# Kernel tuning notes

Measured on AMD Instinct MI355X. Metric: run time of the kernel, lower is better.

The kernel has to match this reference:

```python
"""One layer of a hybrid decoder trunk with parallel head groups (Hymba-style).

The mixing width (D_MIX = D_MODEL) is split into two head groups that read the
same pre-RMSNormed input through ONE combined input projection:
  group A: DSA-style sparse softmax attention. A lightweight token indexer
           I[t,s] = sum_h w[t,h] * relu(q_idx[t,h] . k_idx[s]) selects the top-k
           causal keys per query (k = min(256, L/4)); the selected keys/values are
           gathered and attended with QK-norm and a T5 relative-position bias.
  group B: stick-breaking attention (no softmax, no positional encoding),
           strictly causal, computed in log space, swept in 128-query blocks.
Each group output is multiplied by its own SiLU gate (Mamba-block widening),
the groups are concatenated and mapped back by ONE output projection, and added
to the residual stream.

Inputs:  x (BATCH, SEQ, D_MODEL) float32 plus per-layer parameters and the
         T5 bias table shared by all layers.
Output:  (BATCH, SEQ, D_MODEL) float32.
"""
import math
import jax, jax.numpy as jnp
from jax import lax
import numpy as np

D_MODEL = 1024
BATCH = 8
SEQ = 2048
DEPTH = 1

D_MIX = D_MODEL
HEAD_DIM = 64
D_A = D_MIX // 2
D_B = D_MIX - D_A
N_HEADS_A = D_A // HEAD_DIM
N_HEADS_B = D_B // HEAD_DIM
IDX_HEADS = 16
IDX_DIM = 64
TOPK_MAX = 256
NUM_BUCKETS = 32
MAX_DISTANCE = 128
Q_BLOCK = 128
SPARSE_Q_BLOCK = 64
RMS_EPS = 1e-6
IDX_SCALE = (IDX_HEADS * IDX_DIM) ** -0.5

SPLIT_SIZES = (
    D_A, D_A, D_A, D_A,
    IDX_HEADS * IDX_DIM, IDX_DIM, IDX_HEADS,
    D_B, D_B, D_B, D_B,
)
D_IN_PROJ = sum(SPLIT_SIZES)


def rms_norm(x, gain):
    xf = x.astype(jnp.float32)
    y = xf * lax.rsqrt(jnp.mean(xf * xf, axis=-1, keepdims=True) + RMS_EPS)
    return (y * gain.astype(jnp.float32)).astype(x.dtype)


def split_columns(a):
    offsets = np.cumsum(SPLIT_SIZES)[:-1].tolist()
    return jnp.split(a, offsets, axis=-1)


def t5_bucket(dist):
    """Causal (unidirectional) T5 bucket of a non-negative distance t - s."""
    max_exact = NUM_BUCKETS // 2
    d = jnp.maximum(dist, 0)
    d_f = jnp.maximum(d, 1).astype(jnp.float32)
    large = max_exact + (jnp.log(d_f / max_exact) / math.log(MAX_DISTANCE / max_exact)
                         * (NUM_BUCKETS - max_exact)).astype(jnp.int32)
    large = jnp.minimum(large, NUM_BUCKETS - 1)
    return jnp.where(d < max_exact, d, large)


def to_blocks(a, block):
    b, l = a.shape[0], a.shape[1]
    return jnp.moveaxis(a.reshape(b, l // block, block, *a.shape[2:]), 1, 0)


def from_blocks(a):
    a = jnp.moveaxis(a, 0, 1)
    return a.reshape(a.shape[0], a.shape[1] * a.shape[2], *a.shape[3:])


def dsa_sparse_attention(q, k, v, q_idx, k_idx, w_idx, rel_bias):
    """q, k, v: (B, L, H, dh) with q, k already QK-normed.
    q_idx: (B, L, IDX_HEADS, IDX_DIM); k_idx: (B, L, IDX_DIM); w_idx: (B, L, IDX_HEADS).
    rel_bias: (NUM_BUCKETS, H). Returns (B, L, H, dh)."""
    b, l, h, dh = q.shape
    topk = min(TOPK_MAX, l // 4)
    nb = l // SPARSE_Q_BLOCK
    key_pos = jnp.arange(l, dtype=jnp.int32)
    scale = dh ** -0.5
    gather = jax.vmap(lambda src, idx: src[idx])

    def block(args):
        qb, qib, wb, t0 = args
        t = t0 + jnp.arange(SPARSE_Q_BLOCK, dtype=jnp.int32)
        causal = key_pos[None, :] <= t[:, None]
        dots = jnp.einsum('btid,bsd->btis', qib, k_idx).astype(jnp.float32)
        score = jnp.einsum('bti,btis->bts', wb.astype(jnp.float32) * IDX_SCALE,
                           jax.nn.relu(dots))
        score = jnp.where(causal[None], score, -jnp.inf)
        _, sel = lax.top_k(score, topk)
        valid = sel <= t[None, :, None]
        k_sel = gather(k, sel)
        v_sel = gather(v, sel)
        logits = jnp.einsum('bthd,btkhd->bthk', qb, k_sel).astype(jnp.float32) * scale
        bias = rel_bias[t5_bucket(t[None, :, None] - sel)]
        logits = logits + jnp.moveaxis(bias.astype(jnp.float32), -1, 2)
        logits = jnp.where(valid[:, :, None, :], logits, -jnp.inf)
        p = jax.nn.softmax(logits, axis=-1)
        return jnp.einsum('bthk,btkhd->bthd', p.astype(v.dtype), v_sel)

    starts = jnp.arange(nb, dtype=jnp.int32) * SPARSE_Q_BLOCK
    out = lax.map(block, (to_blocks(q, SPARSE_Q_BLOCK), to_blocks(q_idx, SPARSE_Q_BLOCK),
                          to_blocks(w_idx, SPARSE_Q_BLOCK), starts))
    return from_blocks(out)


def stick_breaking_attention(q, k, v):
    """q, k, v: (B, L, H, dh). A[t,s] = beta[t,s] * prod_{s<j<t} (1 - beta[t,j]),
    beta = sigmoid(q.k / sqrt(dh)), strictly causal. Returns (B, L, H, dh)."""
    b, l, h, dh = q.shape
    nb = l // Q_BLOCK
    key_pos = jnp.arange(l, dtype=jnp.int32)
    scale = dh ** -0.5

    def block(args):
        qb, t0 = args
        t = t0 + jnp.arange(Q_BLOCK, dtype=jnp.int32)
        strict = key_pos[None, :] < t[:, None]
        z = jnp.einsum('bthd,bshd->bhts', qb, k).astype(jnp.float32) * scale
        log_beta = jax.nn.log_sigmoid(z)
        log_one_minus = jnp.where(strict, jax.nn.log_sigmoid(-z), 0.0)
        suffix = lax.cumsum(log_one_minus, axis=3, reverse=True) - log_one_minus
        a = jnp.where(strict, jnp.exp(log_beta + suffix), 0.0)
        return jnp.einsum('bhts,bshd->bthd', a.astype(v.dtype), v)

    starts = jnp.arange(nb, dtype=jnp.int32) * Q_BLOCK
    out = lax.map(block, (to_blocks(q, Q_BLOCK), starts))
    return from_blocks(out)


def setup_inputs(seed: int = 0) -> dict:
    key = jax.random.key(seed)
    ks = jax.random.split(key, 8)
    x = jax.random.normal(ks[0], (BATCH, SEQ, D_MODEL), jnp.float32)
    norm_gain = 1.0 + 0.05 * jax.random.normal(ks[1], (DEPTH, D_MODEL), jnp.float32)
    w_in = jax.random.normal(ks[2], (DEPTH, D_MODEL, D_IN_PROJ), jnp.float32) * D_MODEL ** -0.5
    q_norm_gain = 1.0 + 0.05 * jax.random.normal(ks[3], (DEPTH, HEAD_DIM), jnp.float32)
    k_norm_gain = 1.0 + 0.05 * jax.random.normal(ks[4], (DEPTH, HEAD_DIM), jnp.float32)
    rel_bias = 0.5 * jax.random.normal(ks[5], (NUM_BUCKETS, N_HEADS_A), jnp.float32)
    w_out = jax.random.normal(ks[6], (DEPTH, D_MIX, D_MODEL), jnp.float32) * D_MIX ** -0.5
    return {"x": x, "norm_gain": norm_gain, "w_in": w_in, "q_norm_gain": q_norm_gain,
            "k_norm_gain": k_norm_gain, "rel_bias": rel_bias, "w_out": w_out}


def reference(x, norm_gain, w_in, q_norm_gain, k_norm_gain, rel_bias, w_out):
    b, l, _ = x.shape
    for layer in range(DEPTH):
        h = rms_norm(x, norm_gain[layer])
        proj = jnp.einsum('bld,dp->blp', h, w_in[layer])
        q_a, k_a, v_a, g_a, q_i, k_i, w_i, q_b, k_b, v_b, g_b = split_columns(proj)
        q_a = rms_norm(q_a.reshape(b, l, N_HEADS_A, HEAD_DIM), q_norm_gain[layer])
        k_a = rms_norm(k_a.reshape(b, l, N_HEADS_A, HEAD_DIM), k_norm_gain[layer])
        v_a = v_a.reshape(b, l, N_HEADS_A, HEAD_DIM)
        q_i = q_i.reshape(b, l, IDX_HEADS, IDX_DIM)
        o_a = dsa_sparse_attention(q_a, k_a, v_a, q_i, k_i, w_i, rel_bias)
        o_a = o_a.reshape(b, l, D_A) * jax.nn.silu(g_a)
        o_b = stick_breaking_attention(q_b.reshape(b, l, N_HEADS_B, HEAD_DIM),
                                       k_b.reshape(b, l, N_HEADS_B, HEAD_DIM),
                                       v_b.reshape(b, l, N_HEADS_B, HEAD_DIM))
        o_b = o_b.reshape(b, l, D_B) * jax.nn.silu(g_b)
        mixed = jnp.concatenate([o_a, o_b], axis=-1)
        x = x + jnp.einsum('blm,md->bld', mixed, w_out[layer])
    return x
```

## Files before the change

### kernel.hip

```cpp
#include <hip/hip_runtime.h>
#include <stdint.h>

typedef _Float16 h16;

constexpr int NB = 8, SEQ = 2048, DM = 1024, MTOK = NB * SEQ;
constexpr int NPROJ = 5200;
constexpr float LOG2E = 1.4426950408889634f;
constexpr float QSCALE = 0.125f * LOG2E;
constexpr float IDXS = 0.03125f;
constexpr float RMS_EPS = 1e-6f;
constexpr int TOPK = 256;
constexpr int C_QA = 0, C_KA = 512, C_VA = 1024, C_GA = 1536, C_QI = 2048, C_KI = 3072, C_WI = 3136, C_QB = 3152, C_KB = 3664, C_VB = 4176, C_GB = 4688;

constexpr size_t MiB = 1u << 20;
constexpr size_t WS_CTL = 0, WS_HN = 1 * MiB, WS_W1T = 33 * MiB, WS_W2T = 44 * MiB;
constexpr size_t WS_QA = 46 * MiB, WS_KA = 62 * MiB, WS_VA = 78 * MiB, WS_GA = 94 * MiB, WS_QI = 110 * MiB, WS_KI = 142 * MiB, WS_WI = 144 * MiB;
constexpr size_t WS_QB = 145 * MiB, WS_KB = 161 * MiB, WS_VB = 177 * MiB, WS_GB = 193 * MiB, WS_MASK = 209 * MiB, WS_MIX = WS_HN, WS_FREE = 213 * MiB;

__device__ const unsigned char T5_BUCKET[128] = {0, 1, 2, 3, 4, 5, 6, 7, 8, 9, 10, 11, 12, 13, 14, 15, 16, 16, 16, 17, 17, 18, 18, 18, 19, 19, 19, 20, 20, 20, 20, 21, 21, 21, 21, 22, 22, 22, 22, 22, 23, 23, 23, 23, 23, 23, 24, 24, 24, 24, 24, 24, 25, 25, 25, 25, 25, 25, 25, 26, 26, 26, 26, 26, 26, 26, 26, 27, 27, 27, 27, 27, 27, 27, 27, 27, 27, 28, 28, 28, 28, 28, 28, 28, 28, 28, 28, 29, 29, 29, 29, 29, 29, 29, 29, 29, 29, 29, 29, 30, 30, 30, 30, 30, 30, 30, 30, 30, 30, 30, 30, 30, 30, 31, 31, 31, 31, 31, 31, 31, 31, 31, 31, 31, 31, 31, 31, 31};

__device__ __forceinline__ float wave_sum(float v) {
#pragma unroll
    for (int o = 1; o < 64; o <<= 1) v += __shfl_xor(v, o);
    return v;
}
__device__ __forceinline__ unsigned fkey(float f) { const unsigned u = __float_as_uint(f); return (u & 0x80000000u) ? ~u : (u | 0x80000000u); }
#define LAS __attribute__((address_space(3)))
typedef _Float16 h16x8 __attribute__((ext_vector_type(8)));
typedef _Float16 h16x4 __attribute__((ext_vector_type(4)));
typedef _Float16 h16x2 __attribute__((ext_vector_type(2)));
typedef float f32x2 __attribute__((ext_vector_type(2)));
typedef float f32x4 __attribute__((ext_vector_type(4)));
typedef float f32x16 __attribute__((ext_vector_type(16)));
typedef unsigned u32x4 __attribute__((ext_vector_type(4)));
typedef unsigned u32x2 __attribute__((ext_vector_type(2)));
typedef short s16x4 __attribute__((ext_vector_type(4)));

constexpr int NTHR = 512, NWAVE = 8;
constexpr int N1PAD = 5120;
constexpr int W3ROW = 5120;
constexpr int LDS_BYTES = 147456;

struct Params {
    const float *x, *norm_gain, *w_in, *qg, *kg, *rel_bias, *w_out;
    float* out; unsigned char* ws; int use_cg, pad;
};

__device__ __forceinline__ int opaque_tid() { int t = threadIdx.x; asm volatile("" : "+v"(t)); return t; }
typedef __bf16 bf16x2_t __attribute__((ext_vector_type(2)));
__device__ __forceinline__ unsigned pk2b(float lo, float hi) { f32x2 v = {lo, hi}; bf16x2_t b = __builtin_convertvector(v, bf16x2_t); return __builtin_bit_cast(unsigned, b); }
__device__ __forceinline__ unsigned pk2h(float lo, float hi) { f32x2 v = {lo, hi}; h16x2 h = __builtin_convertvector(v, h16x2); return __builtin_bit_cast(unsigned, h); }

__host__ __device__ __forceinline__ int phys_of_logical(int lt) { const int wc = lt >> 6, bj = (lt >> 5) & 1, fq = (lt >> 3) & 3, n = (lt >> 2) & 1, reg = lt & 3; return 128 * bj + 32 * wc + 16 * n + 4 * fq + reg; }
__host__ __device__ __forceinline__ int phys_of_logical2(int lt) { const int wc = lt >> 6, bj = (lt >> 5) & 1, n = (lt >> 4) & 1, fq = (lt >> 2) & 3, reg = lt & 3; return 128 * bj + 32 * wc + 16 * n + 4 * fq + reg; }
__host__ __device__ __forceinline__ int w1_row_of_col(int c) {
    int pn, lt;
    if (c < 3072) { pn = c >> 8; lt = c & 255; } else if (c < 3152) { return W3ROW + (c - 3072); } else { const int cc = c - 3152; pn = 12 + (cc >> 8); lt = cc & 255; }
    return 256 * pn + phys_of_logical(lt);
}

namespace pg8 {
constexpr int BM = 256, BK = 64, HALF = 128, HTB = HALF * BK * 2, STAGE_BYTES = 8 * HTB, NXCD = 8, WGM = 8;
__host__ __device__ __forceinline__ int lds_byte(int r, int c) { const int st = (r >> 4) * 2 + (c >> 5), rr = r & 15, cc = c & 31, ob = rr * 64 + cc * 2; return st * 1024 + (ob ^ (((ob >> 9) & 1) << 5)); }
__host__ __device__ __forceinline__ void stage_rc(int b, int& R, int& C) { const int st = b / 1024, sb = b % 1024, swz = sb ^ (((sb >> 9) & 1) << 5); R = (st >> 1) * 16 + swz / 64; C = (st & 1) * 32 + (swz % 64) / 2; }
struct Unit { int pm, pn; };
struct Gemm { const h16* A; const h16* Bt; int M, N, K; };
struct StaticOrder {
    int nM, nN, nwg, G, c;
    __host__ __device__ void init(int M, int N, int G_, int c_) { nM = M / BM; nN = N / BM; nwg = nM * nN; G = G_; c = c_; }
    __host__ __device__ bool next(int i, Unit& u) const {
        const long L = (long)i * G + c; if (L >= nwg) return false;
        int wgid = (int)L; { const int q = nwg / NXCD, r = nwg % NXCD, xcd = wgid % NXCD, off = wgid / NXCD; wgid = (xcd < r ? xcd * (q + 1) : r * (q + 1) + (xcd - r) * q) + off; }
        const int nig = WGM * nN, gid = wgid / nig, fm = gid * WGM, gsz = (nM - fm) < WGM ? (nM - fm) : WGM;
        u.pm = fm + ((wgid % nig) % gsz); u.pn = (wgid % nig) / gsz; return true;
    }
};
template <class Epi, class Sched, bool ALIGN_EPI = false, bool SP2 = false, int AUXA = 0>
__device__ __forceinline__ void gemm_phase(LAS unsigned char* lds, const Gemm g, const Sched& S, const Epi& E) {
    const int tid = opaque_tid(), wid = __builtin_amdgcn_readfirstlane(tid >> 6), lane = tid & 63, wr = wid >> 2, wc = wid & 3, fr = lane & 15, fq = lane >> 4;
    const int K = g.K, nt = K / BK;
    unsigned voffA[2], voffB[2];
#pragma unroll
    for (int i = 0; i < 2; ++i) { int R, C; stage_rc(tid * 16 + i * 8192, R, C); voffA[i] = (unsigned)(R * K + C) * 2u; voffB[i] = (unsigned)(R * K + C) * 2u; }
    const size_t kstep = (size_t)(BK * 2);
    const size_t hstep = (size_t)HALF * K * 2;
    const size_t tstep = 2 * hstep;
    const unsigned ldsw = (unsigned)wid * 1024u;
    const int aoff = lds_byte(wr * 64 + fr, fq * 8), boff = lds_byte(wc * 32 + fr, fq * 8);
#define PG8_SA(b, h) (((b) * 2 + (h)) * HTB)
#define PG8_SB(b, h) ((4 + (b) * 2 + (h)) * HTB)
#define PG8_STAGE(bufoff, gbase, voff) do { _Pragma("unroll") for (int _i = 0; _i < 2; ++_i) { \
        if constexpr (AUXA != 0) { if ((bufoff) < 4 * HTB) __builtin_amdgcn_global_load_lds((const unsigned*)((const char*)(gbase) + (voff)[_i]), (LAS unsigned*)(lds + (bufoff) + ldsw + _i * 8192), 16, 0, AUXA); \
                                   else __builtin_amdgcn_global_load_lds((const unsigned*)((const char*)(gbase) + (voff)[_i]), (LAS unsigned*)(lds + (bufoff) + ldsw + _i * 8192), 16, 0, 0); } \
        else __builtin_amdgcn_global_load_lds((const unsigned*)((const char*)(gbase) + (voff)[_i]), (LAS unsigned*)(lds + (bufoff) + ldsw + _i * 8192), 16, 0, 0); } } while (0)
#define PG8_LDA(dst, b, h) do { _Pragma("unroll") for (int m = 0; m < 4; ++m) _Pragma("unroll") for (int k = 0; k < 2; ++k) dst[m][k] = *(const LAS h16x8*)(lds + PG8_SA(b, h) + aoff + m * 2048 + k * 1024); } while (0)
#define PG8_LDB(dst, b, h) do { _Pragma("unroll") for (int n = 0; n < 2; ++n) _Pragma("unroll") for (int k = 0; k < 2; ++k) dst[n][k] = *(const LAS h16x8*)(lds + PG8_SB(b, h) + boff + n * 2048 + k * 1024); } while (0)
#define PG8_MMA(ai, bj, At, Bt) do { __builtin_amdgcn_s_setprio(1); _Pragma("unroll") for (int m = 0; m < 4; ++m) _Pragma("unroll") for (int n = 0; n < 2; ++n) _Pragma("unroll") for (int k = 0; k < 2; ++k) \
        acc[ai][bj][m][n] = __builtin_amdgcn_mfma_f32_16x16x32_f16(Bt[n][k], At[m][k], acc[ai][bj][m][n], 0, 0, 0); __builtin_amdgcn_s_setprio(0); } while (0)
#define PG8_WAIT_V(n) asm volatile("s_waitcnt vmcnt(" #n ")" ::: "memory")
#define PG8_WAIT_L(n) asm volatile("s_waitcnt lgkmcnt(" #n ")" ::: "memory")
#define PG8_BAR __builtin_amdgcn_s_barrier()
#define PG8_SCHED __builtin_amdgcn_sched_barrier(0)
    Unit cur, nxt; int ui = 0;
    if (!S.next(0, cur)) return;
    f32x4 acc[2][2][4][2];
#pragma unroll
    for (int a = 0; a < 2; ++a)
#pragma unroll
        for (int b = 0; b < 2; ++b)
#pragma unroll
            for (int m = 0; m < 4; ++m)
#pragma unroll
                for (int n = 0; n < 2; ++n) acc[a][b][m][n] = (f32x4){0.f, 0.f, 0.f, 0.f};
    h16x8 At[4][2], B0[2][2], B1[2][2];
    const char* cA = (const char*)g.A + (size_t)cur.pm * tstep; const char* cB = (const char*)g.Bt + (size_t)cur.pn * tstep;
    if constexpr (SP2) {
        PG8_STAGE(PG8_SB(0, 0), cB, voffB); PG8_STAGE(PG8_SB(0, 1), cB + hstep, voffB); PG8_STAGE(PG8_SA(0, 0), cA, voffA); PG8_STAGE(PG8_SA(0, 1), cA + hstep, voffA);
        if (wr == 1) PG8_BAR;
        PG8_WAIT_V(2); PG8_BAR;
        PG8_STAGE(PG8_SB(1, 0), cB + kstep, voffB); PG8_STAGE(PG8_SA(1, 0), cA + kstep, voffA); PG8_STAGE(PG8_SB(1, 1), cB + hstep + kstep, voffB);
        PG8_WAIT_V(6); PG8_BAR;
    } else {
        PG8_STAGE(PG8_SB(0, 0), cB, voffB); PG8_STAGE(PG8_SA(0, 0), cA, voffA); PG8_STAGE(PG8_SB(0, 1), cB + hstep, voffB); PG8_STAGE(PG8_SA(0, 1), cA + hstep, voffA);
        if (wr == 1) PG8_BAR;
        PG8_WAIT_V(4); PG8_BAR;
        PG8_STAGE(PG8_SB(1, 0), cB + kstep, voffB); PG8_STAGE(PG8_SA(1, 0), cA + kstep, voffA); PG8_STAGE(PG8_SB(1, 1), cB + hstep + kstep, voffB);
        PG8_WAIT_V(6); PG8_BAR;
    }
    for (;;) {
        const bool has_next = S.next(ui + 1, nxt);
        const char* nA = has_next ? (const char*)g.A + (size_t)nxt.pm * tstep : cA; const char* nB = has_next ? (const char*)g.Bt + (size_t)nxt.pn * tstep : cB;
        for (int t = 0; t < nt; t += 2) {
            const bool last = (t == nt - 2);
            const char* a1 = cA + (size_t)(t + 1) * kstep;
            const char* a2 = last ? nA : cA + (size_t)(t + 2) * kstep; const char* b2 = last ? nB : cB + (size_t)(t + 2) * kstep;
            const char* a3 = a2 + kstep; const char* b3 = b2 + kstep;
            if constexpr (SP2) {
            PG8_LDB(B0, 0, 0); PG8_LDB(B1, 0, 1); PG8_SCHED; PG8_LDA(At, 0, 0); PG8_STAGE(PG8_SA(1, 1), a1 + hstep, voffA);
            PG8_WAIT_V(8); PG8_WAIT_L(0); PG8_BAR; PG8_MMA(0, 0, At, B0); PG8_MMA(0, 1, At, B1); PG8_BAR; PG8_SCHED;
            PG8_LDA(At, 0, 1); PG8_STAGE(PG8_SB(0, 0), b2, voffB); PG8_STAGE(PG8_SB(0, 1), b2 + hstep, voffB); PG8_STAGE(PG8_SA(0, 0), a2, voffA);
            PG8_WAIT_V(8); PG8_WAIT_L(0); PG8_BAR; PG8_MMA(1, 0, At, B0); PG8_MMA(1, 1, At, B1); PG8_BAR; PG8_SCHED;
            PG8_LDB(B0, 1, 0); PG8_LDB(B1, 1, 1); PG8_SCHED; PG8_LDA(At, 1, 0); PG8_STAGE(PG8_SA(0, 1), a2 + hstep, voffA);
            PG8_WAIT_V(8); PG8_WAIT_L(0); PG8_BAR; PG8_MMA(0, 0, At, B0); PG8_MMA(0, 1, At, B1); PG8_BAR; PG8_SCHED;
            PG8_LDA(At, 1, 1); PG8_STAGE(PG8_SB(1, 0), b3, voffB); PG8_STAGE(PG8_SB(1, 1), b3 + hstep, voffB); PG8_STAGE(PG8_SA(1, 0), a3, voffA);
            PG8_WAIT_V(8); PG8_WAIT_L(0); PG8_BAR; PG8_MMA(1, 0, At, B0); PG8_MMA(1, 1, At, B1); PG8_BAR; PG8_SCHED;
            } else {
            PG8_LDB(B0, 0, 0); PG8_SCHED; PG8_LDA(At, 0, 0); PG8_STAGE(PG8_SA(1, 1), a1 + hstep, voffA);
// ... 173 lines not shown
            for (int j = 0; j < 4; ++j) { const f32x4 g = ((const f32x4*)p.norm_gain)[lane + 64 * j]; u32x2 w; w.x = pk2h(v[r][j].x * rs * g.x, v[r][j].y * rs * g.y); w.y = pk2h(v[r][j].z * rs * g.z, v[r][j].w * rs * g.w); o8[64 * j] = w; }
        }
    }
}
__device__ __forceinline__ void phase_gemm1(const Params& p, LAS unsigned char* lds, int bid, int nblk) {
    pg8::Gemm g{(const h16*)(p.ws + WS_HN), (const h16*)(p.ws + WS_W1T), MTOK, N1PAD, DM};
    pg8::StaticOrder S; S.init(MTOK, N1PAD, nblk, bid);
    EpiProj E{p.ws, p.qg, p.kg};
    pg8::gemm_phase<EpiProj, pg8::StaticOrder, true, true>(lds, g, S, E);
}

constexpr int KW_STR = 528;
__device__ __forceinline__ void phase_kiwi(const Params& p, LAS unsigned char* lds, int bid, int nblk) {
    const int tid = opaque_tid(), lane = tid & 63, wv = __builtin_amdgcn_readfirstlane(tid >> 6), r32 = lane & 31, hh = lane >> 5;
    const h16* HN = (const h16*)(p.ws + WS_HN); const h16* W3 = (const h16*)(p.ws + WS_W1T) + (size_t)W3ROW * DM;
    const int rt = wv & 1, ct = wv >> 1;
    for (int blk = bid; blk < MTOK / 64; blk += nblk) {
        const int tok0 = blk * 64;
        f32x16 acc = f32x16{};
        u32x4 stg[10];
#define KW_LOAD(KC) _Pragma("unroll") for (int i = 0; i < 10; ++i) { const int idx = tid + 512 * i; const int row = idx >> 5, ch = idx & 31; \
                const h16* src = row < 64 ? HN + (size_t)(tok0 + row) * DM + (KC) * 256 + ch * 8 : W3 + (size_t)(row - 64) * DM + (KC) * 256 + ch * 8; stg[i] = *(const u32x4*)src; }
        KW_LOAD(0)
        for (int kc = 0; kc < 4; ++kc) {
            __syncthreads();
#pragma unroll
            for (int i = 0; i < 10; ++i) { const int idx = tid + 512 * i; *(LAS u32x4*)(lds + (idx >> 5) * KW_STR + (idx & 31) * 16) = stg[i]; }
            if (kc < 3) { KW_LOAD(kc + 1) }
            asm volatile("s_waitcnt lgkmcnt(0)\n\ts_barrier" ::: "memory");
            if (ct < 3) {
                LAS const unsigned char* ap = lds + (64 + ct * 32 + r32) * KW_STR + hh * 16;
                LAS const unsigned char* bp = lds + (rt * 32 + r32) * KW_STR + hh * 16;
#pragma unroll
                for (int ks = 0; ks < 16; ++ks) acc = __builtin_amdgcn_mfma_f32_32x32x16_f16(*(LAS const h16x8*)(ap + ks * 32), *(LAS const h16x8*)(bp + ks * 32), acc, 0, 0, 0);
            }
        }
#undef KW_LOAD
        const size_t tok = (size_t)(tok0 + rt * 32 + r32);
        if (ct < 2) {
            h16* o = (h16*)(p.ws + WS_KI) + tok * 64 + ct * 32 + 4 * hh;
#pragma unroll
            for (int g = 0; g < 4; ++g) { u32x2 w; w.x = pk2h(acc[4 * g], acc[4 * g + 1]); w.y = pk2h(acc[4 * g + 2], acc[4 * g + 3]); *(u32x2*)(o + 8 * g) = w; }
        } else if (ct == 2) {
            float* o = (float*)(p.ws + WS_WI) + tok * 16 + 4 * hh;
#pragma unroll
            for (int g = 0; g < 2; ++g) *(f32x4*)(o + 8 * g) = (f32x4){acc[4 * g] * IDXS, acc[4 * g + 1] * IDXS, acc[4 * g + 2] * IDXS, acc[4 * g + 3] * IDXS};
        }
    }
}
__device__ __forceinline__ void phase_gemm2(const Params& p, LAS unsigned char* lds, int bid, int nblk) {
    pg8::Gemm g{(const h16*)(p.ws + WS_MIX), (const h16*)(p.ws + WS_W2T), MTOK, DM, DM};
    pg8::StaticOrder S; S.init(MTOK, DM, nblk, bid);
    EpiOut E{p.x, p.out};
    pg8::gemm_phase<EpiOut, pg8::StaticOrder, true, true, 16>(lds, g, S, E);
}
#define XB_TMO      128
#define XB_XCNT(j)  (256  + 64 * (j))
#define XB_XSUB(j)  (1280 + 64 * (j))
#define XB_XGEN(j)  (2304 + 64 * (j))
#define XB_TOP      3328
#define XB_TOPGEN   3392
#define XCD_BAR_WORDS 3456
#define XB_SPIN_CAP (1u << 22)
__device__ __forceinline__ unsigned xb_ld(unsigned* p)              { return __hip_atomic_load(p, __ATOMIC_RELAXED, __HIP_MEMORY_SCOPE_AGENT); }
__device__ __forceinline__ unsigned xb_add(unsigned* p, unsigned v) { return __hip_atomic_fetch_add(p, v, __ATOMIC_RELAXED, __HIP_MEMORY_SCOPE_AGENT); }
__device__ __forceinline__ unsigned xb_xcc_id() { return (unsigned)__builtin_amdgcn_s_getreg((3 << 11) | 20) & 0xFu; }
#define XB_SPIN(cond, bar) do { unsigned _sp = 0; while (cond) { __builtin_amdgcn_s_sleep(1); \
    if ((++_sp & 255u) == 0u) { if (xb_ld(&(bar)[XB_TMO])) break; if (_sp > XB_SPIN_CAP) { atomicAdd(&(bar)[XB_TMO], 1u); break; } } } } while (0)
struct XcdBarrier { unsigned* bar; unsigned x; volatile LAS unsigned* st; };
__device__ __forceinline__ XcdBarrier xcd_barrier_post(unsigned* bar, volatile LAS unsigned* st) {
    XcdBarrier b; b.bar = bar; b.x = xb_xcc_id(); b.st = st;
    if (threadIdx.x == 0) (void)xb_add(&bar[XB_XCNT(b.x)], 1u);
    return b;
}
__device__ __forceinline__ void xcd_barrier_complete(unsigned* bar, unsigned x, unsigned& nloc, unsigned& nx) {
    const unsigned G = gridDim.x * gridDim.y * gridDim.z;
    unsigned sum, cnt, mine, sp = 0u;
    for (;;) {
        sum = 0u; cnt = 0u; mine = 0u;
#pragma unroll
        for (unsigned j = 0; j < 16; ++j) { const unsigned c = xb_ld(&bar[XB_XCNT(j)]); sum += c; cnt += (c > 0u) ? 1u : 0u; mine = (j == x) ? c : mine; }
        if (sum == G) break;
        __builtin_amdgcn_s_sleep(1);
        if ((++sp & 255u) == 0u) { if (xb_ld(&bar[XB_TMO])) break; if (sp > XB_SPIN_CAP) { atomicAdd(&bar[XB_TMO], 1u); break; } }
    }
    nloc = mine > 0u ? mine : 1u; nx = cnt > 0u ? cnt : 1u;
}
template <bool REL = true, bool ACQ = true>
__device__ __forceinline__ void xcd_barrier(const XcdBarrier& b) {
    asm volatile("s_waitcnt vmcnt(0)" ::: "memory");
    __syncthreads();
    if (threadIdx.x == 0) {
        unsigned* bar = b.bar;
        __builtin_amdgcn_s_waitcnt(0);
        unsigned nloc = b.st[0], nx = b.st[1];
        if (nloc == 0u) { xcd_barrier_complete(bar, b.x, nloc, nx); b.st[0] = nloc; b.st[1] = nx; }
        const unsigned old = xb_add(&bar[XB_XSUB(b.x)], 1u);
        const unsigned gen = old / nloc;
        if (old + 1u == (gen + 1u) * nloc) {
            if constexpr (REL) __builtin_amdgcn_fence(__ATOMIC_RELEASE, "agent");
            asm volatile("s_waitcnt vmcnt(0)" ::: "memory");
            const unsigned og = xb_add(&bar[XB_TOP], 1u);
            const unsigned tg = og / nx;
            if (og + 1u == (tg + 1u) * nx) xb_add(&bar[XB_TOPGEN], 1u);
            else XB_SPIN(xb_ld(&bar[XB_TOPGEN]) == tg, bar);
            xb_add(&bar[XB_XGEN(b.x)], 1u);
            if constexpr (ACQ) __builtin_amdgcn_fence(__ATOMIC_ACQUIRE, "agent");
            asm volatile("s_waitcnt vmcnt(0)" ::: "memory");
        } else {
            XB_SPIN(xb_ld(&bar[XB_XGEN(b.x)]) == gen, bar);
            if constexpr (ACQ) __builtin_amdgcn_fence(__ATOMIC_ACQUIRE, "agent");
            asm volatile("s_waitcnt vmcnt(0)" ::: "memory");
        }
    }
    __syncthreads();
}
#define XB_FLAT(k)  (3520 + 64 * (k))
__device__ __forceinline__ void flat_arrive(const XcdBarrier& b, int k) {
    asm volatile("s_waitcnt vmcnt(0)" ::: "memory");
    __syncthreads();
    if (threadIdx.x == 0) (void)xb_add(&b.bar[XB_FLAT(k)], 1u);
}
__device__ __forceinline__ void flat_wait(const XcdBarrier& b, int k) {
    if (threadIdx.x == 0) { const unsigned G = gridDim.x * gridDim.y * gridDim.z; XB_SPIN(xb_ld(&b.bar[XB_FLAT(k)]) < G, b.bar); }
    __syncthreads();
}
__device__ __forceinline__ int crow(int r, int hi) { return (r & 3) + 8 * (r >> 2) + 4 * hi; }
constexpr int KSTR = 144, VSTR = 192;
constexpr int KT_BYTES = 64 * KSTR, VT_BYTES = 64 * VSTR;
constexpr int MT_BYTES = 2048;
constexpr int ATT_BUF = KT_BYTES + VT_BYTES + MT_BYTES;
constexpr int ATT_TAB = 2 * ATT_BUF;
constexpr int OSTR = 144, ATT_OST = ATT_TAB + 2304;
constexpr float SB_EXIT = 64.f;
__device__ __forceinline__ s16x4 vtr(LAS const unsigned char* p) { return __builtin_amdgcn_ds_read_tr16_b64_v4i16((LAS s16x4*)p); }
__device__ __forceinline__ h16x8 mk8(s16x4 a, s16x4 b) { typedef short s16x8 __attribute__((ext_vector_type(8))); s16x8 r = {a[0], a[1], a[2], a[3], b[0], b[1], b[2], b[3]}; return __builtin_bit_cast(h16x8, r); }
__device__ __forceinline__ h16x8 pack8(float a0, float a1, float a2, float a3, float a4, float a5, float a6, float a7) {
    u32x4 w; w.x = pk2h(a0, a1); w.y = pk2h(a2, a3); w.z = pk2h(a4, a5); w.w = pk2h(a6, a7); return __builtin_bit_cast(h16x8, w); }
__device__ __forceinline__ float bcast_lo(float v) { const unsigned u = __float_as_uint(v); auto rr = __builtin_amdgcn_permlane32_swap(u, u, false, false); return __uint_as_float(rr[0]); }
__device__ __forceinline__ f32x16 splat16(float v) { f32x16 r;
#pragma unroll
    for (int i = 0; i < 16; ++i) r[i] = v;
    return r; }

struct KVStage { u32x4 k, v; unsigned m; };
template <bool MASK>
__device__ __forceinline__ void kv_load(KVStage& st, const h16* Kg, const h16* Vg, const unsigned* Mg, int tile, int tid) {
    const size_t off = (size_t)(tile * 64 + (tid >> 3)) * 512 + (tid & 7) * 8;
    const h16* kp = Kg + off; const h16* vp = Vg + off;
    asm volatile("global_load_dwordx4 %0, %1, off" : "=v"(st.k) : "v"(kp) : "memory");
    asm volatile("global_load_dwordx4 %0, %1, off" : "=v"(st.v) : "v"(vp) : "memory");
    if (MASK) { const unsigned* mp = Mg + (size_t)(2 * tile + (tid >> 8)) * SEQ + (tid & 255); asm volatile("global_load_dword %0, %1, off" : "=v"(st.m) : "v"(mp) : "memory"); }
}
template <int N>
__device__ __forceinline__ void kv_wait(KVStage& st) {
    asm volatile("s_waitcnt vmcnt(%0)" :: "n"(N) : "memory");
    asm volatile("" : "+v"(st.k), "+v"(st.v), "+v"(st.m));
}
template <bool MASK>
__device__ __forceinline__ void kv_store(const KVStage& st, LAS unsigned char* buf, int tid) {
    *(LAS u32x4*)(buf + (tid >> 3) * KSTR + (tid & 7) * 16) = st.k;
    *(LAS u32x4*)(buf + KT_BYTES + (tid >> 3) * VSTR + (tid & 7) * 16) = st.v;
    if (MASK) *(LAS unsigned*)(buf + KT_BYTES + VT_BYTES + tid * 4) = st.m;
}
__device__ __forceinline__ f32x16 qk_tile(LAS const unsigned char* kb, int sub, const h16x8 (&qf)[4], int r32, int hh, f32x16 cinit = f32x16{}) {
    LAS const unsigned char* kp = kb + (sub * 32 + r32) * KSTR + hh * 16;
    f32x16 acc = cinit;
#pragma unroll
    for (int ks = 0; ks < 4; ++ks) { const h16x8 kf = *(LAS const h16x8*)(kp + ks * 32); acc = __builtin_amdgcn_mfma_f32_32x32x16_f16(kf, qf[ks], acc, 0, 0, 0); }
    return acc;
}
__device__ __forceinline__ void pv_tile(f32x16 (&o)[2], LAS const unsigned char* vb, int sub, const h16x8 (&pa)[2], int lane) {
    const int g = lane >> 4, i = lane & 15, q = i >> 2, pp = i & 3;
    LAS const unsigned char* vp = vb + (sub * 32 + 4 * (g >> 1) + q) * VSTR + (16 * (g & 1) + 4 * pp) * 2;
#pragma unroll
    for (int db = 0; db < 2; ++db)
#pragma unroll
        for (int s2 = 0; s2 < 2; ++s2) {
            const s16x4 lo = vtr(vp + (16 * s2) * VSTR + db * 64), hi = vtr(vp + (16 * s2 + 8) * VSTR + db * 64);
            o[db] = __builtin_amdgcn_mfma_f32_32x32x16_f16(pa[s2], mk8(lo, hi), o[db], 0, 0, 0);
        }
}
__device__ __forceinline__ void st16_wt(void* p, const u32x4& v) { asm volatile("global_store_dwordx4 %0, %1, off sc1\n\ts_nop 1" :: "v"(p), "v"(v) : "memory"); }
__device__ __forceinline__ void att_store(const f32x16 (&o)[2], LAS unsigned char* ost, const LAS float* rs, const h16* Gg, h16* Og, int qw, int lane) {
    const int r32 = lane & 31, hh = lane >> 5;
#pragma unroll
    for (int db = 0; db < 2; ++db)
#pragma unroll
        for (int r = 0; r < 16; ++r) *(LAS h16*)(ost + crow(r, hh) * OSTR + (32 * db + r32) * 2) = (h16)o[db][r];
    asm volatile("s_waitcnt lgkmcnt(0)" ::: "memory");
    const int ch = lane & 7;
#pragma unroll
    for (int i = 0; i < 4; ++i) {
        const int row = 8 * i + (lane >> 3);
        const float sc = rs ? 1.f / rs[row] : 1.f;
        const size_t tok = (size_t)(qw + row);
        const h16x8 ov = *(const LAS h16x8*)(ost + row * OSTR + ch * 16);
        const h16x8 gv = *(const h16x8*)(Gg + tok * 512 + ch * 8);
        u32x4 w;
        w.x = pk2h((float)ov[0] * sc * (float)gv[0], (float)ov[1] * sc * (float)gv[1]); w.y = pk2h((float)ov[2] * sc * (float)gv[2], (float)ov[3] * sc * (float)gv[3]);
        w.z = pk2h((float)ov[4] * sc * (float)gv[4], (float)ov[5] * sc * (float)gv[5]); w.w = pk2h((float)ov[6] * sc * (float)gv[6], (float)ov[7] * sc * (float)gv[7]);
        st16_wt(Og + tok * 1024 + ch * 8, w);
    }
}
__device__ __forceinline__ void k_frags(h16x8 (&kf)[4], LAS const unsigned char* kb, int sub, int r32, int hh) {
    LAS const unsigned char* kp = kb + (sub * 32 + r32) * KSTR + hh * 16;
#pragma unroll
    for (int ks = 0; ks < 4; ++ks) kf[ks] = *(LAS const h16x8*)(kp + ks * 32);
}
__device__ __forceinline__ void v_frags(h16x8 (&vf)[2][2], LAS const unsigned char* vb, int sub, int lane) {
    const int g = lane >> 4, i = lane & 15, q = i >> 2, pp = i & 3;
    LAS const unsigned char* vp = vb + (sub * 32 + 4 * (g >> 1) + q) * VSTR + (16 * (g & 1) + 4 * pp) * 2;
#pragma unroll
    for (int db = 0; db < 2; ++db)
#pragma unroll
        for (int s2 = 0; s2 < 2; ++s2) vf[db][s2] = mk8(vtr(vp + (16 * s2) * VSTR + db * 64), vtr(vp + (16 * s2 + 8) * VSTR + db * 64));
}
__device__ __forceinline__ f32x16 qk_mma(const h16x8 (&kf)[4], const h16x8 (&qf)[4], f32x16 acc) {
#pragma unroll
    for (int ks = 0; ks < 4; ++ks) acc = __builtin_amdgcn_mfma_f32_32x32x16_f16(kf[ks], qf[ks], acc, 0, 0, 0);
    return acc;
}
__device__ __forceinline__ void pv_mma(f32x16 (&o)[2], const h16x8 (&vf)[2][2], const h16x8 (&pa)[2]) {
#pragma unroll
    for (int db = 0; db < 2; ++db)
#pragma unroll
        for (int s2 = 0; s2 < 2; ++s2) o[db] = __builtin_amdgcn_mfma_f32_32x32x16_f16(pa[s2], vf[db][s2], o[db], 0, 0, 0);
}

typedef short b16x8 __attribute__((ext_vector_type(8)));
__device__ __forceinline__ b16x8 pack8b(float a0, float a1, float a2, float a3, float a4, float a5, float a6, float a7) {
    u32x4 w; w.x = pk2b(a0, a1); w.y = pk2b(a2, a3); w.z = pk2b(a4, a5); w.w = pk2b(a6, a7); return __builtin_bit_cast(b16x8, w); }
__device__ __forceinline__ void pv_mma_b(f32x16 (&o)[2], const h16x8 (&vf)[2][2], const b16x8 (&pa)[2]) {
#pragma unroll
    for (int db = 0; db < 2; ++db)
#pragma unroll
        for (int s2 = 0; s2 < 2; ++s2) o[db] = __builtin_amdgcn_mfma_f32_32x32x16_bf16(pa[s2], __builtin_bit_cast(b16x8, vf[db][s2]), o[db], 0, 0, 0);
}
#define SCHED_FENCE() __builtin_amdgcn_sched_barrier(0)
#define LDS_BARRIER() asm volatile("s_waitcnt lgkmcnt(0)\n\ts_barrier" ::: "memory")
__device__ __forceinline__ void att_unit(int u, int& b, int& h, int& qb) { const int pass = u >> 8, x = u & 7, m = (u >> 3) & 31; h = x; b = 4 * pass + (m & 3); qb = pass ? (m >> 2) : 7 - (m >> 2); }


constexpr int HALF_LDS = 65536;
constexpr int MISC_OFF = 131072;
struct Half { int hf, ht, hw, lane; LAS unsigned char* lds; LAS unsigned* bar; unsigned tgt; };
__device__ __forceinline__ Half half_init(LAS unsigned char* lds_all) {
    const int tid = opaque_tid(); Half H;
    H.hf = __builtin_amdgcn_readfirstlane(tid >> 8); H.ht = tid & 255; H.hw = __builtin_amdgcn_readfirstlane((tid >> 6) & 3); H.lane = tid & 63;
    H.lds = lds_all + H.hf * HALF_LDS; H.bar = (LAS unsigned*)(lds_all + MISC_OFF + 64 + 64 * H.hf); H.tgt = 0u;
    return H;
}
__device__ __forceinline__ void half_barrier(Half& H) {
    asm volatile("s_waitcnt lgkmcnt(0)" ::: "memory");
    H.tgt += 4u;
// ... 327 lines not shown
                    for (int r = 0; r < 16; ++r) { const int ib = __float_as_int(acc[r]); sc = __builtin_fmaf(wq[r], __int_as_float(ib > 0 ? ib : 0), sc); }
                    key = fkey(sc);
                    if (j == ntile - 1) key = (32 * j + c <= t) ? key : 0u;
                }
                sb[jj * 64 + lane] = key;
#pragma unroll
                for (int ks = 0; ks < 4; ++ks) bk[ks] = bn[ks];
            }
#pragma unroll
            for (int jj = 0; jj < 8; ++jj) u[8 * g + jj] = sb[jj * 64 + lane];
            if (g + 1 < ngroup) ik_store(sk, lds + ((g + 1) & 1) * IK_BUF, tid);
            asm volatile("s_waitcnt lgkmcnt(0)\n\ts_barrier" ::: "memory");
        }
    }
    if (has_next) idx_prefetch(pre_next, p, nb, nqt);
    unsigned T = 1u; bool exact = true;
    if (t0 >= TOPK) {
        unsigned kmax = 0u, kmin1 = 0xFFFFFFFFu;
#define IDX_MM(J0) _Pragma("unroll") for (int j = (J0); j < (J0) + 16; ++j) { kmax = kmax > u[j] ? kmax : u[j]; const unsigned v1 = u[j] - 1u; kmin1 = kmin1 < v1 ? kmin1 : v1; }
        IDX_MM(0)
        if (ntile > 16) { IDX_MM(16) if (ntile > 32) { IDX_MM(32) if (ntile > 48) { IDX_MM(48) } } }
#undef IDX_MM
        kmax = half_umax(kmax); kmin1 = ~half_umax(~kmin1);
        unsigned lo_k = kmin1 + 1u, hi_k = kmax + 1u;
        float lo_f = keyf(lo_k), hi_f = keyf(hi_k);
        float f_lo = (float)(t + 1) - ((float)TOPK - 0.5f), f_hi = -((float)TOPK - 0.5f);
        int side = 0; bool done = false; exact = false; T = lo_k;
        if (hi_k - lo_k <= 1u) done = true;
        for (int it = 0; it < 64; ++it) {
            unsigned mid_k;
            if (it < 24) { const float mid_f = hi_f - (hi_f - lo_f) * (f_hi / (f_hi - f_lo)); mid_k = fkey(mid_f); } else mid_k = lo_k + ((hi_k - lo_k) >> 1);
            mid_k = mid_k < lo_k + 1u ? lo_k + 1u : (mid_k > hi_k - 1u ? hi_k - 1u : mid_k);
            int c0 = 0, c1 = 0, c2 = 0, c3 = 0;
#define IDX_CNT(J0) _Pragma("unroll") for (int j = (J0); j < (J0) + 16; j += 4) { \
                asm volatile("v_cmp_ge_u32_e64 s[20:21], %4, %8\n\tv_cmp_ge_u32_e64 s[22:23], %5, %8\n\tv_cmp_ge_u32_e64 s[24:25], %6, %8\n\tv_cmp_ge_u32_e64 s[26:27], %7, %8\n\t" \
                             "v_addc_co_u32_e64 %0, s[28:29], 0, %0, s[20:21]\n\tv_addc_co_u32_e64 %1, s[28:29], 0, %1, s[22:23]\n\tv_addc_co_u32_e64 %2, s[28:29], 0, %2, s[24:25]\n\tv_addc_co_u32_e64 %3, s[28:29], 0, %3, s[26:27]" \
                             : "+v"(c0), "+v"(c1), "+v"(c2), "+v"(c3) : "v"(u[j]), "v"(u[j + 1]), "v"(u[j + 2]), "v"(u[j + 3]), "v"(mid_k) \
                             : "s20", "s21", "s22", "s23", "s24", "s25", "s26", "s27", "s28", "s29"); }
            IDX_CNT(0)
            if (ntile > 16) { IDX_CNT(16) if (ntile > 32) { IDX_CNT(32) if (ntile > 48) { IDX_CNT(48) } } }
#undef IDX_CNT
            const int cnt = half_sum((c0 + c1) + (c2 + c3));
            if (!done) {
                if (cnt == TOPK) { T = mid_k; exact = true; done = true; }
                else if (cnt > TOPK) { lo_k = mid_k; lo_f = keyf(mid_k); f_lo = (float)cnt - ((float)TOPK - 0.5f); if (side > 0) f_hi *= 0.5f; side = 1; }
                else { hi_k = mid_k; hi_f = keyf(mid_k); f_hi = (float)cnt - ((float)TOPK - 0.5f); if (side < 0) f_lo *= 0.5f; side = -1; }
                if (!done && hi_k - lo_k <= 1u) { T = lo_k; done = true; }
            }
            if (__all(done)) break;
        }
    }
    LAS unsigned long long* tb = (LAS unsigned long long*)(lds + IK_SB + 16384) + wv;
    if (__all(exact)) {
#define IDX_OUT(J0) _Pragma("unroll") for (int j = (J0); j < (J0) + 16; ++j) { const unsigned long long bal = __ballot(u[j] >= T); if (lane == 0) tb[j * 8] = bal; }
        IDX_OUT(0)
        if (ntile > 16) { IDX_OUT(16) if (ntile > 32) { IDX_OUT(32) if (ntile > 48) { IDX_OUT(48) } } }
#undef IDX_OUT
    } else {
        int ngt = 0;
#pragma unroll
        for (int j = 0; j < 64; ++j) ngt += (u[j] > T) ? 1 : 0;
        ngt = half_sum(ngt);
        const int need = exact ? (1 << 30) : TOPK - ngt;
        int base = 0;
#pragma unroll
        for (int j = 0; j < 64; ++j) {
            const bool eq = (u[j] == T);
            const unsigned long long be = __ballot(eq);
            const unsigned mh = hi ? (unsigned)(be >> 32) : (unsigned)be;
            const int rank = base + __popc(mh & ((1u << c) - 1u));
            const bool sel = (u[j] > T) || (eq && rank < need);
            base += __popc(mh);
            const unsigned long long bal = __ballot(sel);
            if (lane == 0) tb[j * 8] = bal;
        }
    }
    __syncthreads();
    __hip_atomic_store((unsigned long long*)(Mg + (size_t)(tid >> 3) * SEQ + qt * 16 + 2 * (tid & 7)), ((LAS const unsigned long long*)(lds + IK_SB + 16384))[tid], __ATOMIC_RELAXED, __HIP_MEMORY_SCOPE_AGENT);
}
__device__ __forceinline__ void idx_deal(int u, int& b, int& qt) {
    b = u & 7; const int kk = (u >> 3) & 31, r = u >> 8; qt = r == 0 ? 127 - kk : (r == 1 ? 64 + kk : (r == 2 ? 63 - kk : kk));
}
__device__ __forceinline__ void phase_idx(const Params& p, LAS unsigned char* lds, int bid, int nblk) {
    IdxPre pa, pb;
    int u = bid; if (u >= 1024) return;
    int b, qt; idx_deal(u, b, qt);
    idx_prefetch(pa, p, b, qt);
    for (;;) {
        int un = u + nblk, nb = 0, nqt = 0; bool hn = un < 1024; if (hn) idx_deal(un, nb, nqt);
        idx_unit(p, lds, b, qt, pa, hn, nb, nqt, pb);
        if (!hn) break;
        u = un; b = nb; qt = nqt; un = u + nblk; hn = un < 1024; if (hn) idx_deal(un, nb, nqt);
        idx_unit(p, lds, b, qt, pb, hn, nb, nqt, pa);
        if (!hn) break;
        u = un; b = nb; qt = nqt;
    }
}
#include <cstdio>
__global__ void __launch_bounds__(NTHR, 2) k_fused(Params p) {
    extern __shared__ __attribute__((aligned(16))) unsigned char lds_raw[];
    LAS unsigned char* lds = (LAS unsigned char*)lds_raw;
    const int bid = blockIdx.x, nblk = gridDim.x;
    volatile LAS unsigned* st = (volatile LAS unsigned*)(lds + MISC_OFF);
    if (threadIdx.x < 64) st[threadIdx.x] = 0u;
    __syncthreads();
    Half H = half_init(lds);
    const XcdBarrier bar = xcd_barrier_post((unsigned*)(p.ws + WS_CTL), st);
    phase_prologue(p, lds, bid, nblk);
    xcd_barrier(bar);
    phase_gemm1(p, lds, bid, nblk);
    phase_kiwi(p, lds, bid, nblk);
    xcd_barrier(bar);
    phase_idx(p, lds, bid, nblk);
    flat_arrive(bar, 0);
    phase_sb2(p, H, bid, nblk);
    flat_wait(bar, 0);
    phase_sa(p, lds, bid, nblk);
    xcd_barrier<false, false>(bar);
    phase_gemm2(p, lds, bid, nblk);
}

extern "C" void kernel_launch(void* const* d_in, const int* in_sizes, int n_in, void* d_out, int out_size, void* d_ws, size_t ws_size, hipStream_t stream) {
    static int grid_blocks = 0;
    if (!grid_blocks) {
        int dev = 0, cus = 0, per_cu = 0;
        (void)hipGetDevice(&dev);
        (void)hipDeviceGetAttribute(&cus, hipDeviceAttributeMultiprocessorCount, dev);
        (void)hipFuncSetAttribute((const void*)k_fused, hipFuncAttributeMaxDynamicSharedMemorySize, LDS_BYTES);
        (void)hipOccupancyMaxActiveBlocksPerMultiprocessor(&per_cu, (const void*)k_fused, NTHR, LDS_BYTES);
        if (per_cu < 1) per_cu = 1;
        if (per_cu > 1) per_cu = 1;
        grid_blocks = cus * per_cu;
    }
    (void)hipMemsetAsync((char*)d_ws + WS_CTL, 0, 16384, stream);
    Params p{};
    p.x = (const float*)d_in[0]; p.norm_gain = (const float*)d_in[1]; p.w_in = (const float*)d_in[2]; p.qg = (const float*)d_in[3]; p.kg = (const float*)d_in[4];
    p.rel_bias = (const float*)d_in[5]; p.w_out = (const float*)d_in[6]; p.out = (float*)d_out; p.ws = (unsigned char*)d_ws; p.use_cg = 0; p.pad = 0;
    void* args[] = {&p};
    hipError_t e = hipLaunchCooperativeKernel((const void*)k_fused, dim3(grid_blocks), dim3(NTHR), args, LDS_BYTES, stream);
    if (e != hipSuccess) fprintf(stderr, "cooperative launch failed: %s (grid %d)\n", hipGetErrorString(e), grid_blocks);
}
```

Before: 435.7 us.

## Drop cache-policy loads, write-through stores and fence elision; batch top-k ballots via writelane

Removes the special cache-policy bit on the A-operand LDS loads in the output GEMM, replaces the write-through sc1 stores of attention output with plain stores, and restores full release/acquire fences on the barrier before the output GEMM. It also rewrites the exact-threshold top-k mask output to compute four compares at once and assemble ballot bits into per-lane registers with v_writelane, followed by a single store per lane instead of a lane-0 store per column. These are mixed changes: some undo earlier tuning (which may add fence or cache cost), while the inline-asm path aims to cut ballot and LDS store overhead in the indexer.

```diff
diff --git a/kernel.hip b/kernel.hip
--- a/kernel.hip
+++ b/kernel.hip
@@ -67,15 +67,15 @@
 struct Gemm { const h16* A; const h16* Bt; int M, N, K; };
 struct StaticOrder {
     int nM, nN, nwg, G, c;
-    __host__ __device__ void init(int M, int N, int G_, int c_) { nM = M / BM; nN = N / BM; nwg = nM * nN; G = G_; c = c_; }
-    __host__ __device__ bool next(int i, Unit& u) const {
+    __host__ __device__ __forceinline__ void init(int M, int N, int G_, int c_) { nM = M / BM; nN = N / BM; nwg = nM * nN; G = G_; c = c_; }
+    __host__ __device__ __forceinline__ bool next(int i, Unit& u) const {
         const long L = (long)i * G + c; if (L >= nwg) return false;
         int wgid = (int)L; { const int q = nwg / NXCD, r = nwg % NXCD, xcd = wgid % NXCD, off = wgid / NXCD; wgid = (xcd < r ? xcd * (q + 1) : r * (q + 1) + (xcd - r) * q) + off; }
         const int nig = WGM * nN, gid = wgid / nig, fm = gid * WGM, gsz = (nM - fm) < WGM ? (nM - fm) : WGM;
         u.pm = fm + ((wgid % nig) % gsz); u.pn = (wgid % nig) / gsz; return true;
     }
 };
-template <class Epi, class Sched, bool ALIGN_EPI = false, bool SP2 = false, int AUXA = 0>
+template <class Epi, class Sched, bool ALIGN_EPI = false, bool SP2 = false>
 __device__ __forceinline__ void gemm_phase(LAS unsigned char* lds, const Gemm g, const Sched& S, const Epi& E) {
     const int tid = opaque_tid(), wid = __builtin_amdgcn_readfirstlane(tid >> 6), lane = tid & 63, wr = wid >> 2, wc = wid & 3, fr = lane & 15, fq = lane >> 4;
     const int K = g.K, nt = K / BK;
@@ -89,10 +89,8 @@
     const int aoff = lds_byte(wr * 64 + fr, fq * 8), boff = lds_byte(wc * 32 + fr, fq * 8);
 #define PG8_SA(b, h) (((b) * 2 + (h)) * HTB)
 #define PG8_SB(b, h) ((4 + (b) * 2 + (h)) * HTB)
-#define PG8_STAGE(bufoff, gbase, voff) do { _Pragma("unroll") for (int _i = 0; _i < 2; ++_i) { \
-        if constexpr (AUXA != 0) { if ((bufoff) < 4 * HTB) __builtin_amdgcn_global_load_lds((const unsigned*)((const char*)(gbase) + (voff)[_i]), (LAS unsigned*)(lds + (bufoff) + ldsw + _i * 8192), 16, 0, AUXA); \
-                                   else __builtin_amdgcn_global_load_lds((const unsigned*)((const char*)(gbase) + (voff)[_i]), (LAS unsigned*)(lds + (bufoff) + ldsw + _i * 8192), 16, 0, 0); } \
-        else __builtin_amdgcn_global_load_lds((const unsigned*)((const char*)(gbase) + (voff)[_i]), (LAS unsigned*)(lds + (bufoff) + ldsw + _i * 8192), 16, 0, 0); } } while (0)
+#define PG8_STAGE(bufoff, gbase, voff) do { _Pragma("unroll") for (int _i = 0; _i < 2; ++_i) \
+        __builtin_amdgcn_global_load_lds((const unsigned*)((const char*)(gbase) + (voff)[_i]), (LAS unsigned*)(lds + (bufoff) + ldsw + _i * 8192), 16, 0, 0); } while (0)
 #define PG8_LDA(dst, b, h) do { _Pragma("unroll") for (int m = 0; m < 4; ++m) _Pragma("unroll") for (int k = 0; k < 2; ++k) dst[m][k] = *(const LAS h16x8*)(lds + PG8_SA(b, h) + aoff + m * 2048 + k * 1024); } while (0)
 #define PG8_LDB(dst, b, h) do { _Pragma("unroll") for (int n = 0; n < 2; ++n) _Pragma("unroll") for (int k = 0; k < 2; ++k) dst[n][k] = *(const LAS h16x8*)(lds + PG8_SB(b, h) + boff + n * 2048 + k * 1024); } while (0)
 #define PG8_MMA(ai, bj, At, Bt) do { __builtin_amdgcn_s_setprio(1); _Pragma("unroll") for (int m = 0; m < 4; ++m) _Pragma("unroll") for (int n = 0; n < 2; ++n) _Pragma("unroll") for (int k = 0; k < 2; ++k) \
@@ -372,7 +370,7 @@
     pg8::Gemm g{(const h16*)(p.ws + WS_MIX), (const h16*)(p.ws + WS_W2T), MTOK, DM, DM};
     pg8::StaticOrder S; S.init(MTOK, DM, nblk, bid);
     EpiOut E{p.x, p.out};
-    pg8::gemm_phase<EpiOut, pg8::StaticOrder, true, true, 16>(lds, g, S, E);
+    pg8::gemm_phase<EpiOut, pg8::StaticOrder, true, true>(lds, g, S, E);
 }
 #define XB_TMO      128
 #define XB_XCNT(j)  (256  + 64 * (j))
@@ -406,7 +404,6 @@
     }
     nloc = mine > 0u ? mine : 1u; nx = cnt > 0u ? cnt : 1u;
 }
-template <bool REL = true, bool ACQ = true>
 __device__ __forceinline__ void xcd_barrier(const XcdBarrier& b) {
     asm volatile("s_waitcnt vmcnt(0)" ::: "memory");
     __syncthreads();
@@ -418,18 +415,18 @@
         const unsigned old = xb_add(&bar[XB_XSUB(b.x)], 1u);
         const unsigned gen = old / nloc;
         if (old + 1u == (gen + 1u) * nloc) {
-            if constexpr (REL) __builtin_amdgcn_fence(__ATOMIC_RELEASE, "agent");
+            __builtin_amdgcn_fence(__ATOMIC_RELEASE, "agent");
             asm volatile("s_waitcnt vmcnt(0)" ::: "memory");
             const unsigned og = xb_add(&bar[XB_TOP], 1u);
             const unsigned tg = og / nx;
             if (og + 1u == (tg + 1u) * nx) xb_add(&bar[XB_TOPGEN], 1u);
             else XB_SPIN(xb_ld(&bar[XB_TOPGEN]) == tg, bar);
             xb_add(&bar[XB_XGEN(b.x)], 1u);
-            if constexpr (ACQ) __builtin_amdgcn_fence(__ATOMIC_ACQUIRE, "agent");
+            __builtin_amdgcn_fence(__ATOMIC_ACQUIRE, "agent");
             asm volatile("s_waitcnt vmcnt(0)" ::: "memory");
         } else {
             XB_SPIN(xb_ld(&bar[XB_XGEN(b.x)]) == gen, bar);
-            if constexpr (ACQ) __builtin_amdgcn_fence(__ATOMIC_ACQUIRE, "agent");
+            __builtin_amdgcn_fence(__ATOMIC_ACQUIRE, "agent");
             asm volatile("s_waitcnt vmcnt(0)" ::: "memory");
         }
     }
@@ -501,7 +498,6 @@
             o[db] = __builtin_amdgcn_mfma_f32_32x32x16_f16(pa[s2], mk8(lo, hi), o[db], 0, 0, 0);
         }
 }
-__device__ __forceinline__ void st16_wt(void* p, const u32x4& v) { asm volatile("global_store_dwordx4 %0, %1, off sc1\n\ts_nop 1" :: "v"(p), "v"(v) : "memory"); }
 __device__ __forceinline__ void att_store(const f32x16 (&o)[2], LAS unsigned char* ost, const LAS float* rs, const h16* Gg, h16* Og, int qw, int lane) {
     const int r32 = lane & 31, hh = lane >> 5;
 #pragma unroll
@@ -520,7 +516,7 @@
         u32x4 w;
         w.x = pk2h((float)ov[0] * sc * (float)gv[0], (float)ov[1] * sc * (float)gv[1]); w.y = pk2h((float)ov[2] * sc * (float)gv[2], (float)ov[3] * sc * (float)gv[3]);
         w.z = pk2h((float)ov[4] * sc * (float)gv[4], (float)ov[5] * sc * (float)gv[5]); w.w = pk2h((float)ov[6] * sc * (float)gv[6], (float)ov[7] * sc * (float)gv[7]);
-        st16_wt(Og + tok * 1024 + ch * 8, w);
+        *(u32x4*)(Og + tok * 1024 + ch * 8) = w;
     }
 }
 __device__ __forceinline__ void k_frags(h16x8 (&kf)[4], LAS const unsigned char* kb, int sub, int r32, int hh) {
@@ -954,10 +950,17 @@
     }
     LAS unsigned long long* tb = (LAS unsigned long long*)(lds + IK_SB + 16384) + wv;
     if (__all(exact)) {
-#define IDX_OUT(J0) _Pragma("unroll") for (int j = (J0); j < (J0) + 16; ++j) { const unsigned long long bal = __ballot(u[j] >= T); if (lane == 0) tb[j * 8] = bal; }
+        unsigned vlo = 0u, vhi = 0u;
+#define IDX_OUT(J0) _Pragma("unroll") for (int j = (J0); j < (J0) + 16; j += 4) { \
+            asm volatile("v_cmp_ge_u32_e64 s[20:21], %2, %6\n\tv_cmp_ge_u32_e64 s[22:23], %3, %6\n\tv_cmp_ge_u32_e64 s[24:25], %4, %6\n\tv_cmp_ge_u32_e64 s[26:27], %5, %6\n\t" \
+                         "v_writelane_b32 %0, s20, %7\n\tv_writelane_b32 %1, s21, %7\n\tv_writelane_b32 %0, s22, %8\n\tv_writelane_b32 %1, s23, %8\n\t" \
+                         "v_writelane_b32 %0, s24, %9\n\tv_writelane_b32 %1, s25, %9\n\tv_writelane_b32 %0, s26, %10\n\tv_writelane_b32 %1, s27, %10" \
+                         : "+v"(vlo), "+v"(vhi) : "v"(u[j]), "v"(u[j + 1]), "v"(u[j + 2]), "v"(u[j + 3]), "v"(T), "n"(j), "n"(j + 1), "n"(j + 2), "n"(j + 3) \
+                         : "s20", "s21", "s22", "s23", "s24", "s25", "s26", "s27"); }
         IDX_OUT(0)
         if (ntile > 16) { IDX_OUT(16) if (ntile > 32) { IDX_OUT(32) if (ntile > 48) { IDX_OUT(48) } } }
 #undef IDX_OUT
+        tb[lane * 8] = ((unsigned long long)vhi << 32) | vlo;
     } else {
         int ngt = 0;
 #pragma unroll
@@ -1018,7 +1021,7 @@
     phase_sb2(p, H, bid, nblk);
     flat_wait(bar, 0);
     phase_sa(p, lds, bid, nblk);
-    xcd_barrier<false, false>(bar);
+    xcd_barrier(bar);
     phase_gemm2(p, lds, bid, nblk);
 }
 
```

After: 432.9 us. No clear change (-0.6%).
